# Kernel optimization log

Hardware: AMD Instinct MI355X
Metric: run time of the kernel (lower is better)

## Reference

```python
"""Two-layer hybrid decoder trunk with three parallel causal token mixers per layer.

Each layer: x <- x + W_out( sum_i sigmoid(g_i) * P_i( mixer_i(...) * silu(z_i) ) ), where
h = RMSNorm(x) feeds ONE combined input projection whose columns are partitioned into
  A: multi-scale retention (RetNet, chunkwise-recurrent form, QK-norm + rotary, per-head norm)
  B: stick-breaking attention (no softmax, no positions, strictly causal, 128-query blocks)
  C: S5-style complex-diagonal SSM (groups of 16 channels -> 64-dim complex state, ZOH,
     associative scan), output Re(C h) + D u followed by a GLU
  plus each branch's SiLU gate path and the three per-channel merge-gate logits.
Input x: (BATCH, SEQ, D_MODEL) float32. Per-layer parameters are stacked on a leading DEPTH axis.
Output: (BATCH, SEQ, D_MODEL).
"""
import math
import jax, jax.numpy as jnp
from jax import lax

D_MODEL = 1024
BATCH = 16
SEQ = 2048
DEPTH = 2

RET_HEADS = 4
RET_QK_W = D_MODEL // 2
RET_V_W = D_MODEL
RET_QK_DIM = RET_QK_W // RET_HEADS
RET_V_DIM = RET_V_W // RET_HEADS
RET_CHUNK = 128
ROPE_BASE = 10000.0
SB_HEADS = 8
SB_W = D_MODEL // 2
SB_HEAD_DIM = SB_W // SB_HEADS
SB_BLOCK = 128
SSM_W = D_MODEL // 2
SSM_GROUP = 16
SSM_GROUPS = SSM_W // SSM_GROUP
SSM_STATE = 64
DT_MIN = 1e-3
DT_MAX = 1e-1

EPS = 1e-6
IN_SIZES = (RET_QK_W, RET_QK_W, RET_V_W, RET_V_W,
            SB_W, SB_W, SB_W, SB_W,
            SSM_W, SSM_W,
            D_MODEL, D_MODEL, D_MODEL)
IN_W = sum(IN_SIZES)


F32 = jnp.float32


def rmsnorm(t, g):
    tf = t.astype(F32)
    return tf * lax.rsqrt(jnp.mean(tf * tf, axis=-1, keepdims=True) + EPS) * g.astype(F32)


def rope(t, cos, sin):
    half = t.shape[-1] // 2
    t1, t2 = t[..., :half], t[..., half:]
    return jnp.concatenate([t1 * cos - t2 * sin, t2 * cos + t1 * sin], axis=-1)


def retention(q, k, v, q_norm, k_norm, out_norm, cos, sin):
    B_, S_ = q.shape[:2]
    q = rope(rmsnorm(q, q_norm), cos, sin)
    k = rope(rmsnorm(k, k_norm), cos, sin) * (RET_QK_DIM ** -0.5)
    v = v.astype(F32)
    n = S_ // RET_CHUNK
    qc = q.reshape(B_, n, RET_CHUNK, RET_HEADS, RET_QK_DIM)
    kc = k.reshape(B_, n, RET_CHUNK, RET_HEADS, RET_QK_DIM)
    vc = v.reshape(B_, n, RET_CHUNK, RET_HEADS, RET_V_DIM)
    log_gamma = jnp.log1p(-jnp.exp2(-5.0 - jnp.arange(RET_HEADS, dtype=F32)))
    idx = jnp.arange(RET_CHUNK, dtype=F32)
    rel = idx[:, None] - idx[None, :]
    decay = jnp.where(rel >= 0, jnp.exp(jnp.maximum(rel, 0.0)[None] * log_gamma[:, None, None]), 0.0)
    scores = jnp.einsum('bnihd,bnjhd->bnhij', qc, kc) * decay[None, None]
    inner = jnp.einsum('bnhij,bnjhe->bnihe', scores, vc)
    k_decay = jnp.exp((RET_CHUNK - 1 - idx)[:, None] * log_gamma[None])
    q_decay = jnp.exp((idx + 1)[:, None] * log_gamma[None])
    chunk_kv = jnp.einsum('bnjhd,bnjhe->nbhde', kc * k_decay[:, :, None], vc)
    chunk_decay = jnp.exp(RET_CHUNK * log_gamma)[None, :, None, None]

    def step(state, kv):
        return state * chunk_decay + kv, state

    _, prev = lax.scan(step, jnp.zeros_like(chunk_kv[0]), chunk_kv)
    cross = jnp.einsum('bnihd,nbhde->bnihe', qc * q_decay[:, :, None], prev)
    out = (inner + cross).reshape(B_, S_, RET_HEADS, RET_V_DIM)
    out = rmsnorm(out, out_norm.reshape(RET_HEADS, RET_V_DIM))
    return out.reshape(B_, S_, RET_V_W)


def stick_breaking(q, k, v, q_norm, k_norm):
    B_, S_ = q.shape[:2]
    q = rmsnorm(q, q_norm)
    k = rmsnorm(k, k_norm)
    v = v.astype(F32)
    scale = SB_HEAD_DIM ** -0.5
    outs = []
    for blk in range(S_ // SB_BLOCK):
        start = blk * SB_BLOCK
        end = start + SB_BLOCK
        z = jnp.einsum('bqhd,bkhd->bhqk', q[:, start:end], k[:, :end]) * scale
        t_idx = start + jnp.arange(SB_BLOCK)
        s_idx = jnp.arange(end)
        causal = s_idx[None, :] < t_idx[:, None]
        log_keep = jnp.where(causal, jax.nn.log_sigmoid(-z), 0.0)
        after = lax.cumsum(log_keep, axis=3, reverse=True) - log_keep
        w = jnp.where(causal, jnp.exp(jax.nn.log_sigmoid(z) + after), 0.0)
        outs.append(jnp.einsum('bhqk,bkhd->bqhd', w, v[:, :end]))
    return jnp.concatenate(outs, axis=1).reshape(B_, S_, SB_W)


def _ssm_combine(left, right):
    a1r, a1i, b1r, b1i = left
    a2r, a2i, b2r, b2i = right
    return (a2r * a1r - a2i * a1i,
            a2r * a1i + a2i * a1r,
            a2r * b1r - a2i * b1i + b2r,
            a2r * b1i + a2i * b1r + b2i)


def s5_ssm(u, a_re, a_im, log_dt, b_re, b_im, c_re, c_im, d_skip, w_glu, b_glu):
    B_, S_ = u.shape[:2]
    u = u.astype(F32)
    ug = jnp.swapaxes(u.reshape(B_, S_, SSM_GROUPS, SSM_GROUP), 0, 1)
    a_re = a_re.astype(F32)
    a_im = a_im.astype(F32)
    dt = jnp.exp(log_dt.astype(F32))[:, None]
    mag = jnp.exp(dt * a_re)
    ab_re = mag * jnp.cos(dt * a_im)
    ab_im = mag * jnp.sin(dt * a_im)
    den = a_re * a_re + a_im * a_im
    nr = ab_re - 1.0
    coef_re = (nr * a_re + ab_im * a_im) / den
    coef_im = (ab_im * a_re - nr * a_im) / den
    b_re = b_re.astype(F32)
    b_im = b_im.astype(F32)
    bb_re = coef_re[..., None] * b_re - coef_im[..., None] * b_im
    bb_im = coef_re[..., None] * b_im + coef_im[..., None] * b_re
    bu_re = jnp.einsum('sbgm,gpm->sbgp', ug, bb_re)
    bu_im = jnp.einsum('sbgm,gpm->sbgp', ug, bb_im)
    a_seq_re = jnp.broadcast_to(ab_re[None, None], (S_, 1, SSM_GROUPS, SSM_STATE))
    a_seq_im = jnp.broadcast_to(ab_im[None, None], (S_, 1, SSM_GROUPS, SSM_STATE))
    _, _, h_re, h_im = lax.associative_scan(_ssm_combine, (a_seq_re, a_seq_im, bu_re, bu_im), axis=0)
    y = (jnp.einsum('sbgp,gmp->sbgm', h_re, c_re.astype(F32))
         - jnp.einsum('sbgp,gmp->sbgm', h_im, c_im.astype(F32)))
    y = jnp.swapaxes(y, 0, 1).reshape(B_, S_, SSM_W) + d_skip.astype(F32) * u
    y = jax.nn.gelu(y)
    return y * jax.nn.sigmoid(y @ w_glu.astype(F32) + b_glu.astype(F32))


def hybrid_layer(x, norm_g, w_in, ret_q_norm, ret_k_norm, ret_out_norm, sb_q_norm, sb_k_norm,
                 ssm_a_re, ssm_a_im, ssm_log_dt, ssm_b_re, ssm_b_im, ssm_c_re, ssm_c_im,
                 ssm_d, ssm_w_glu, ssm_b_glu, proj_a, proj_b, proj_c, w_out, cos, sin):
    B_, S_, _ = x.shape
    h = rmsnorm(x, norm_g).astype(x.dtype)
    proj = h @ w_in
    points = []
    acc = 0
    for sz in IN_SIZES[:-1]:
        acc += sz
        points.append(acc)
    (rq, rk, rv, rz, sq, sk, sv, sz_, cu, cz, ga, gb, gc) = jnp.split(proj, points, axis=-1)
    y_a = retention(rq.reshape(B_, S_, RET_HEADS, RET_QK_DIM),
                    rk.reshape(B_, S_, RET_HEADS, RET_QK_DIM),
                    rv.reshape(B_, S_, RET_HEADS, RET_V_DIM),
                    ret_q_norm, ret_k_norm, ret_out_norm, cos, sin) * jax.nn.silu(rz.astype(F32))
    y_b = stick_breaking(sq.reshape(B_, S_, SB_HEADS, SB_HEAD_DIM),
                         sk.reshape(B_, S_, SB_HEADS, SB_HEAD_DIM),
                         sv.reshape(B_, S_, SB_HEADS, SB_HEAD_DIM),
                         sb_q_norm, sb_k_norm) * jax.nn.silu(sz_.astype(F32))
    y_c = s5_ssm(cu, ssm_a_re, ssm_a_im, ssm_log_dt, ssm_b_re, ssm_b_im, ssm_c_re, ssm_c_im,
                 ssm_d, ssm_w_glu, ssm_b_glu) * jax.nn.silu(cz.astype(F32))
    merged = (jax.nn.sigmoid(ga.astype(F32)) * (y_a @ proj_a.astype(F32))
              + jax.nn.sigmoid(gb.astype(F32)) * (y_b @ proj_b.astype(F32))
              + jax.nn.sigmoid(gc.astype(F32)) * (y_c @ proj_c.astype(F32)))
    return x + (merged @ w_out.astype(F32)).astype(x.dtype)


def setup_inputs(seed: int = 0) -> dict:
    key = jax.random.key(seed)
    ks = jax.random.split(key, 24)
    L = DEPTH

    def nrm(k, shape, std):
        return jax.random.normal(k, shape, F32) * std

    def gain(k, shape):
        return 1.0 + 0.05 * jax.random.normal(k, shape, F32)

    n_idx = jnp.arange(SSM_STATE, dtype=F32)
    a_re = -0.5 + 0.01 * jax.random.normal(ks[8], (L, SSM_GROUPS, SSM_STATE), F32)
    a_im = math.pi * n_idx + 0.01 * jax.random.normal(ks[9], (L, SSM_GROUPS, SSM_STATE), F32)
    log_dt = jax.random.uniform(ks[10], (L, SSM_GROUPS), F32, math.log(DT_MIN), math.log(DT_MAX))
    return {
        "x": jax.random.normal(ks[0], (BATCH, SEQ, D_MODEL), F32),
        "norm_g": gain(ks[1], (L, D_MODEL)),
        "w_in": nrm(ks[2], (L, D_MODEL, IN_W), D_MODEL ** -0.5),
        "ret_q_norm": gain(ks[3], (L, RET_QK_DIM)),
        "ret_k_norm": gain(ks[4], (L, RET_QK_DIM)),
        "ret_out_norm": gain(ks[5], (L, RET_V_W)),
        "sb_q_norm": gain(ks[6], (L, SB_HEAD_DIM)),
        "sb_k_norm": gain(ks[7], (L, SB_HEAD_DIM)),
        "ssm_a_re": a_re,
        "ssm_a_im": a_im,
        "ssm_log_dt": log_dt,
        "ssm_b_re": nrm(ks[11], (L, SSM_GROUPS, SSM_STATE, SSM_GROUP), (2 * SSM_GROUP) ** -0.5),
        "ssm_b_im": nrm(ks[12], (L, SSM_GROUPS, SSM_STATE, SSM_GROUP), (2 * SSM_GROUP) ** -0.5),
        "ssm_c_re": nrm(ks[13], (L, SSM_GROUPS, SSM_GROUP, SSM_STATE), SSM_STATE ** -0.5),
        "ssm_c_im": nrm(ks[14], (L, SSM_GROUPS, SSM_GROUP, SSM_STATE), SSM_STATE ** -0.5),
        "ssm_d": nrm(ks[15], (L, SSM_W), 1.0),
        "ssm_w_glu": nrm(ks[16], (L, SSM_W, SSM_W), SSM_W ** -0.5),
        "ssm_b_glu": nrm(ks[17], (L, SSM_W), 0.01),
        "proj_a": nrm(ks[18], (L, RET_V_W, D_MODEL), RET_V_W ** -0.5),
        "proj_b": nrm(ks[19], (L, SB_W, D_MODEL), SB_W ** -0.5),
        "proj_c": nrm(ks[20], (L, SSM_W, D_MODEL), SSM_W ** -0.5),
        "w_out": nrm(ks[21], (L, D_MODEL, D_MODEL), D_MODEL ** -0.5),
    }


def reference(x, norm_g, w_in, ret_q_norm, ret_k_norm, ret_out_norm, sb_q_norm, sb_k_norm,
              ssm_a_re, ssm_a_im, ssm_log_dt, ssm_b_re, ssm_b_im, ssm_c_re, ssm_c_im,
              ssm_d, ssm_w_glu, ssm_b_glu, proj_a, proj_b, proj_c, w_out):
    S_ = x.shape[1]
    half = RET_QK_DIM // 2
    inv_freq = ROPE_BASE ** (-jnp.arange(half, dtype=F32) / half)
    ang = jnp.arange(S_, dtype=F32)[:, None] * inv_freq[None, :]
    cos = jnp.cos(ang)[:, None, :]
    sin = jnp.sin(ang)[:, None, :]
    for l in range(DEPTH):
        x = hybrid_layer(x, norm_g[l], w_in[l], ret_q_norm[l], ret_k_norm[l], ret_out_norm[l],
                         sb_q_norm[l], sb_k_norm[l], ssm_a_re[l], ssm_a_im[l], ssm_log_dt[l],
                         ssm_b_re[l], ssm_b_im[l], ssm_c_re[l], ssm_c_im[l], ssm_d[l],
                         ssm_w_glu[l], ssm_b_glu[l], proj_a[l], proj_b[l], proj_c[l], w_out[l],
                         cos, sin)
    return x
```

## Files before the change

kernel.hip:

```cpp
#include <hip/hip_runtime.h>
#include <hip/hip_cooperative_groups.h>
#include <cstdio>
#include <cstdint>
namespace cg = cooperative_groups;

typedef unsigned short bf16_t;
typedef short bf16x8 __attribute__((ext_vector_type(8)));
typedef short s16x4 __attribute__((ext_vector_type(4)));
typedef float f32x4 __attribute__((ext_vector_type(4)));
typedef float f32x16 __attribute__((ext_vector_type(16)));
typedef unsigned u32x4 __attribute__((ext_vector_type(4)));
#define DI __device__ __forceinline__
#define MFMA16(a, b, c) __builtin_amdgcn_mfma_f32_16x16x32_bf16((a), (b), (c), 0, 0, 0)
#define MFMA32(a, b, c) __builtin_amdgcn_mfma_f32_32x32x16_bf16((a), (b), (c), 0, 0, 0)

constexpr int DM = 1024, SEQ = 2048, HB = 8, TH = HB * SEQ  , PS = 7680  ;
constexpr float EPS = 1e-6f;
constexpr int C_RQ = 0, C_RK = 512, C_RZ = 1024, C_SQ = 2048, C_SK = 2560, C_SZ = 3072, C_CU = 3584, C_CZ = 4096, C_GA = 4608, C_GB = 5632, C_GC = 6656;
constexpr size_t W_IN_T = 0, W_GLU_T = 9437184, PA_T = 9699328, PB_T = 10747904, PC_T = 11272192, WO_T = 11796480, LAYER_W = 12845056;
constexpr size_t OFF_WT = 0;
constexpr size_t OFF_ROPE = 2 * LAYER_W * 2;
constexpr size_t OFF_H = OFF_ROPE + 2 * 2048 * 64 * 4;
constexpr size_t OFF_PROJ = OFF_H + (size_t)TH * 1024 * 2;
constexpr size_t OFF_RVT = OFF_PROJ + (size_t)TH * PS * 2;
// ... 38 lines not shown
  swap32(a.x, b.x); swap32(a.y, b.y);
  *(u32x4*)(p8 + h2 * 8) = u32x4{a.x, a.y, b.x, b.y};
}
DI void load32_pair(const bf16_t* p8, uint2& a, uint2& b, int h2) {
  const u32x4 v = *(const u32x4*)(p8 + h2 * 8);
  a.x = v[0]; a.y = v[1]; b.x = v[2]; b.y = v[3];
  swap32(a.x, b.x); swap32(a.y, b.y);
}
DI int crow(int reg, int h2) { return (reg & 3) + 8 * (reg >> 2) + 4 * h2; }
DI int tid_op() { int t = threadIdx.x; asm volatile("" : "+v"(t)); return t; }
struct Params;
DI unsigned char* ws_op(const Params& p);

constexpr int BK = 64;
DI int lds_byte2(int r, int c) { const int st = (r >> 4) * 2 + (c >> 5), ob = (r & 15) * 64 + (c & 31) * 2; return st * 1024 + (ob ^ (((ob >> 9) & 1) << 5)); }
DI void stage_rc2(int b, int& R, int& C) { const int st = b >> 10, sb = b & 1023, swz = sb ^ (((sb >> 9) & 1) << 5); R = (st >> 1) * 16 + (swz >> 6); C = (st & 1) * 32 + ((swz & 63) >> 1); }
#define WAIT_VM0() asm volatile("s_waitcnt vmcnt(0)" ::: "memory")
template <bool SWAP, int NJ>
DI void gemm_core(const bf16_t* __restrict__ A, int lda, const bf16_t* __restrict__ Bt, int ldb, int K, f32x4 (&acc)[4][NJ], unsigned char* sm, bool pre = false) {
  const int tid = tid_op(), lane = tid & 63, wid = tid >> 6, wm = wid >> 1, wn = wid & 1, fr = lane & 15, fq = lane >> 4;
  int aoff[4], boff[NJ];
#pragma unroll
  for (int i = 0; i < 4; ++i) { int R, C; stage_rc2(wid * 1024 + i * 4096 + lane * 16, R, C); aoff[i] = R * lda + C; }
#pragma unroll
  for (int i = 0; i < NJ; ++i) { int R, C; stage_rc2(wid * 1024 + i * 4096 + lane * 16, R, C); boff[i] = R * ldb + C; }
  const int lo = (fr * 64 + fq * 16) ^ ((fr >> 3) << 5);
  const int nt = K / BK;
  if (!pre) {
    __syncthreads();
#pragma unroll
    for (int i = 0; i < 4; ++i) __builtin_amdgcn_global_load_lds((const unsigned*)(A + aoff[i]), (__attribute__((address_space(3))) unsigned*)(sm + wid * 1024 + i * 4096), 16, 0, 0);
#pragma unroll
    for (int i = 0; i < NJ; ++i) __builtin_amdgcn_global_load_lds((const unsigned*)(Bt + boff[i]), (__attribute__((address_space(3))) unsigned*)(sm + 16384 + wid * 1024 + i * 4096), 16, 0, 0);
  }
  WAIT_VM0();
  __syncthreads();
  for (int t = 0; t < nt; ++t) {
    unsigned char* cur = sm + (t & 1) * 32768;
    unsigned char* nxt = sm + ((t & 1) ^ 1) * 32768;
    if (t + 1 < nt) {
      const int ko = (t + 1) * BK;
#pragma unroll
      for (int i = 0; i < 4; ++i) __builtin_amdgcn_global_load_lds((const unsigned*)(A + aoff[i] + ko), (__attribute__((address_space(3))) unsigned*)(nxt + wid * 1024 + i * 4096), 16, 0, 0);
#pragma unroll
      for (int i = 0; i < NJ; ++i) __builtin_amdgcn_global_load_lds((const unsigned*)(Bt + boff[i] + ko), (__attribute__((address_space(3))) unsigned*)(nxt + 16384 + wid * 1024 + i * 4096), 16, 0, 0);
    }
    bf16x8 af[2][4], bfr[2][NJ];
#pragma unroll
    for (int ks = 0; ks < 2; ++ks) {
#pragma unroll
      for (int i = 0; i < 4; ++i) af[ks][i] = *(const bf16x8*)(cur + ((wm * 4 + i) * 2 + ks) * 1024 + lo);
#pragma unroll
      for (int j = 0; j < NJ; ++j) bfr[ks][j] = *(const bf16x8*)(cur + 16384 + ((wn * NJ + j) * 2 + ks) * 1024 + lo);
      __builtin_amdgcn_sched_barrier(0);
    }
#pragma unroll
    for (int ks = 0; ks < 2; ++ks) {
#pragma unroll
      for (int i = 0; i < 4; ++i)
#pragma unroll
        for (int j = 0; j < NJ; ++j) acc[i][j] = SWAP ? MFMA16(bfr[ks][j], af[ks][i], acc[i][j]) : MFMA16(af[ks][i], bfr[ks][j], acc[i][j]);
      __builtin_amdgcn_sched_barrier(0);
    }
    WAIT_VM0();
    __syncthreads();
  }
}

DI void gemm_issue0(const bf16_t* __restrict__ A, int lda, const bf16_t* __restrict__ Bt, int ldb, unsigned char* sm) {
  const int tid = tid_op(), lane = tid & 63, wid = tid >> 6;
#pragma unroll
  for (int i = 0; i < 4; ++i) {
    int R, C; stage_rc2(wid * 1024 + i * 4096 + lane * 16, R, C);
    __builtin_amdgcn_global_load_lds((const unsigned*)(A + R * lda + C), (__attribute__((address_space(3))) unsigned*)(sm + wid * 1024 + i * 4096), 16, 0, 0);
    __builtin_amdgcn_global_load_lds((const unsigned*)(Bt + R * ldb + C), (__attribute__((address_space(3))) unsigned*)(sm + 16384 + wid * 1024 + i * 4096), 16, 0, 0);
  }
}
template <bool SWAP>
DI void gemm_core256(const bf16_t* __restrict__ A, int lda, const bf16_t* __restrict__ Bt, int ldb, int K, f32x4 (&acc)[8][4], unsigned char* sm) {
  const int tid = tid_op(), lane = tid & 63, wid = tid >> 6, wm = wid >> 1, wn = wid & 1, fr = lane & 15, fq = lane >> 4;
  int aoff[4], boff[2];
#pragma unroll
  for (int i = 0; i < 4; ++i) { const int b = wid * 1024 + i * 4096 + lane * 16, R = b >> 6, c = ((b >> 4) & 3) ^ ((-(R >> 2)) & 3); aoff[i] = R * lda + c * 8; }
#pragma unroll
  for (int i = 0; i < 2; ++i) { const int b = wid * 1024 + i * 4096 + lane * 16, R = b >> 6, c = ((b >> 4) & 3) ^ ((-(R >> 2)) & 3); boff[i] = R * ldb + c * 8; }
  const int lo = fr * 64 + ((fq ^ ((-(fr >> 2)) & 3)) << 4);
  const int nt = K / 32;
  __syncthreads();
#pragma unroll
  for (int i = 0; i < 4; ++i) __builtin_amdgcn_global_load_lds((const unsigned*)(A + aoff[i]), (__attribute__((address_space(3))) unsigned*)(sm + wid * 1024 + i * 4096), 16, 0, 0);
#pragma unroll
  for (int i = 0; i < 2; ++i) __builtin_amdgcn_global_load_lds((const unsigned*)(Bt + boff[i]), (__attribute__((address_space(3))) unsigned*)(sm + 16384 + wid * 1024 + i * 4096), 16, 0, 0);
  WAIT_VM0();
  __syncthreads();
  for (int t = 0; t < nt; ++t) {
    unsigned char* cur = sm + (t & 1) * 24576;
    unsigned char* nxt = sm + ((t & 1) ^ 1) * 24576;
    if (t + 1 < nt) {
      const int ko = (t + 1) * 32;
#pragma unroll
      for (int i = 0; i < 4; ++i) __builtin_amdgcn_global_load_lds((const unsigned*)(A + aoff[i] + ko), (__attribute__((address_space(3))) unsigned*)(nxt + wid * 1024 + i * 4096), 16, 0, 0);
#pragma unroll
      for (int i = 0; i < 2; ++i) __builtin_amdgcn_global_load_lds((const unsigned*)(Bt + boff[i] + ko), (__attribute__((address_space(3))) unsigned*)(nxt + 16384 + wid * 1024 + i * 4096), 16, 0, 0);
    }
    bf16x8 af[8], bfr[4];
#pragma unroll
    for (int i = 0; i < 8; ++i) af[i] = *(const bf16x8*)(cur + (wm * 8 + i) * 1024 + lo);
#pragma unroll
    for (int j = 0; j < 4; ++j) bfr[j] = *(const bf16x8*)(cur + 16384 + (wn * 4 + j) * 1024 + lo);
    __builtin_amdgcn_sched_barrier(0);
#pragma unroll
    for (int i = 0; i < 8; ++i)
#pragma unroll
      for (int j = 0; j < 4; ++j) acc[i][j] = SWAP ? MFMA16(bfr[j], af[i], acc[i][j]) : MFMA16(af[i], bfr[j], acc[i][j]);
    __builtin_amdgcn_sched_barrier(0);
    WAIT_VM0();
    __syncthreads();
  }
}
DI void zero_acc8(f32x4 (&acc)[8][4]) {
#pragma unroll
  for (int i = 0; i < 8; ++i)
#pragma unroll
    for (int j = 0; j < 4; ++j) acc[i][j] = f32x4{0.f, 0.f, 0.f, 0.f};
}
template <int NJ>
DI void zero_acc(f32x4 (&acc)[4][NJ]) {
#pragma unroll
  for (int i = 0; i < 4; ++i)
#pragma unroll
    for (int j = 0; j < NJ; ++j) acc[i][j] = f32x4{0.f, 0.f, 0.f, 0.f};
}

DI void transpose_tile(const float* __restrict__ W, int K, int N, bf16_t* __restrict__ WT, int tile, float* sm) {
  const int tid = tid_op();
  const int ntn = N >> 6, kt = tile / ntn, nt = tile % ntn;
  __syncthreads();
#pragma unroll
  for (int i = 0; i < 4; ++i) {
    int idx = tid + i * 256, row = idx >> 4, c4 = (idx & 15) * 4;
    float4 v = *(const float4*)(W + (size_t)(kt * 64 + row) * N + nt * 64 + c4);
    sm[row * 65 + c4 + 0] = v.x; sm[row * 65 + c4 + 1] = v.y; sm[row * 65 + c4 + 2] = v.z; sm[row * 65 + c4 + 3] = v.w;
  }
  __syncthreads();
  const int n = tid >> 2, kq = (tid & 3) * 16;
  unsigned pk[8];
#pragma unroll
  for (int i = 0; i < 8; ++i) pk[i] = pack2(sm[(kq + 2 * i) * 65 + n], sm[(kq + 2 * i + 1) * 65 + n]);
  uint4* dst = (uint4*)(WT + (size_t)(nt * 64 + n) * K + kt * 64 + kq);
  dst[0] = uint4{pk[0], pk[1], pk[2], pk[3]};
  dst[1] = uint4{pk[4], pk[5], pk[6], pk[7]};
}

DI void ssm_tables(const Params& p, int layer, int g, float* sm) {
  float* pwr = sm; float* pwi = pwr + 33 * 64; float* bbr = pwi + 33 * 64; float* bbi = bbr + 1024; float* cr = bbi + 1024; float* ci = cr + 1024;
  const int tid = tid_op(), gi = layer * 32 + g;
  unsigned char* tb = ws_op(p) + OFF_SSMT + (size_t)gi * SSMT_STRIDE;
  __syncthreads();
  if (tid < 64) {
    const float a_re = p.in[8][gi * 64 + tid], a_im = p.in[9][gi * 64 + tid];
    const float dt = expf(p.in[10][gi]);
    const float mag = expf(dt * a_re);
    const float abr = mag * cosf(dt * a_im), abi = mag * sinf(dt * a_im);
    const float den = a_re * a_re + a_im * a_im, nr = abr - 1.0f;
    const float cfr = (nr * a_re + abi * a_im) / den, cfi = (abi * a_re - nr * a_im) / den;
    const float* bre = p.in[11] + ((size_t)gi * 64 + tid) * 16;
    const float* bim = p.in[12] + ((size_t)gi * 64 + tid) * 16;
    for (int m = 0; m < 16; ++m) { const float br = bre[m], bi = bim[m]; bbr[tid * 16 + m] = cfr * br - cfi * bi; bbi[tid * 16 + m] = cfr * bi + cfi * br; }
    float pr = 1.0f, pi = 0.0f;
    for (int t = 0; t <= 32; ++t) { pwr[t * 64 + tid] = pr; pwi[t * 64 + tid] = pi; const float nr2 = pr * abr - pi * abi, ni2 = pr * abi + pi * abr; pr = nr2; pi = ni2; }
    float* a32 = (float*)(tb + SSMT_A32);
    a32[tid] = pwr[32 * 64 + tid]; a32[64 + tid] = pwi[32 * 64 + tid];
  }
  for (int idx = tid; idx < 1024; idx += 256) { cr[idx] = p.in[13][(size_t)gi * 1024 + idx]; ci[idx] = p.in[14][(size_t)gi * 1024 + idx]; }
  __syncthreads();
  bf16_t* KT = (bf16_t*)(tb + SSMT_KT); bf16_t* P = (bf16_t*)(tb + SSMT_P); bf16_t* Q = (bf16_t*)(tb + SSMT_Q);
  for (int idx = tid; idx < 33 * 256; idx += 256) {
    const int t1 = idx >> 8, m = (idx >> 4) & 15, mp = idx & 15;
    float acc = 0.f;
    if (t1 > 0) {
      const int t = t1 - 1;
      for (int q = 0; q < 64; ++q) {
        const float ar = pwr[t * 64 + q], ai = pwi[t * 64 + q], br = bbr[q * 16 + mp], bi = bbi[q * 16 + mp];
        acc += cr[m * 64 + q] * (ar * br - ai * bi) - ci[m * 64 + q] * (ar * bi + ai * br);
      }
    }
    KT[idx] = f2bf(acc);
  }
  for (int idx = tid; idx < 128 * 512; idx += 256) {
    const int pp = idx >> 9, k = idx & 511, j = k >> 4, mp = k & 15, q = pp & 63, e = 31 - j;
    const float ar = pwr[e * 64 + q], ai = pwi[e * 64 + q], br = bbr[q * 16 + mp], bi = bbi[q * 16 + mp];
    P[idx] = f2bf(pp < 64 ? (ar * br - ai * bi) : (ar * bi + ai * br));
  }
  for (int idx = tid; idx < 512 * 128; idx += 256) {
    const int row = idx >> 7, pp = idx & 127, i = row >> 4, m = row & 15, q = pp & 63;
    const float ar = pwr[(i + 1) * 64 + q], ai = pwi[(i + 1) * 64 + q], c_r = cr[m * 64 + q], c_i = ci[m * 64 + q];
    Q[idx] = f2bf(pp < 64 ? (c_r * ar - c_i * ai) : (-c_r * ai - c_i * ar));
  }
}

DI void phase_prologue(const Params& p, unsigned char* smem) {
  float* sm = (float*)smem;
  bf16_t* wt = (bf16_t*)(ws_op(p) + OFF_WT);
  const int NT = 2 * 3136 + 512 + 64;
  for (int tt = (int)blockIdx.x; tt < NT; tt += gridDim.x) {
    const int t = tt - 64;
    if (t < 0) ssm_tables(p, tt >> 5, tt & 31, sm);
    else if (t < 2 * 3136) {
      const int layer = t / 3136; int r = t % 3136;
      bf16_t* wl = wt + (size_t)layer * LAYER_W;
      if (r < 2304) transpose_tile(p.in[2] + (size_t)layer * 1024 * 9216, 1024, 9216, wl + W_IN_T, r, sm);
      else if (r < 2368) transpose_tile(p.in[16] + (size_t)layer * 512 * 512, 512, 512, wl + W_GLU_T, r - 2304, sm);
      else if (r < 2624) transpose_tile(p.in[18] + (size_t)layer * 1024 * 1024, 1024, 1024, wl + PA_T, r - 2368, sm);
      else if (r < 2752) transpose_tile(p.in[19] + (size_t)layer * 512 * 1024, 512, 1024, wl + PB_T, r - 2624, sm);
      else if (r < 2880) transpose_tile(p.in[20] + (size_t)layer * 512 * 1024, 512, 1024, wl + PC_T, r - 2752, sm);
      else transpose_tile(p.in[21] + (size_t)layer * 1024 * 1024, 1024, 1024, wl + WO_T, r - 2880, sm);
    } else {
      const int idx = (t - 2 * 3136) * 256 + tid_op();
      const int pos = idx >> 6, i = idx & 63;
      const float inv = exp2f(-(float)i * (13.287712379549449f / 64.0f));
      const float ang = (float)pos * inv;
      float* cosT = (float*)(ws_op(p) + OFF_ROPE); float* sinT = cosT + 2048 * 64;
      cosT[idx] = cosf(ang); sinT[idx] = sinf(ang);
    }
  }
}

DI void phase_norm(const Params& p, int layer, int half) {
  const float* xin = (layer == 0 ? p.in[0] : p.out) + (size_t)half * TH * DM;
  const float* g = p.in[1] + layer * DM;
  bf16_t* h = (bf16_t*)(ws_op(p) + OFF_H);
  const int tid_ = tid_op(), lane = tid_ & 63, wave = tid_ >> 6;
  for (int row = (int)blockIdx.x * 4 + wave; row < TH; row += gridDim.x * 4) {
    const float* xr = xin + (size_t)row * DM;
    float4 v[4]; float ss = 0.f;
#pragma unroll
    for (int i = 0; i < 4; ++i) { v[i] = *(const float4*)(xr + (i >> 1) * 512 + lane * 8 + (i & 1) * 4); ss += v[i].x * v[i].x + v[i].y * v[i].y + v[i].z * v[i].z + v[i].w * v[i].w; }
#pragma unroll
    for (int o = 32; o >= 1; o >>= 1) ss += shx(ss, o, lane);
    const float rstd = rsqrtf(ss * (1.0f / 1024.0f) + EPS);
#pragma unroll
    for (int i2 = 0; i2 < 2; ++i2) {
      const int c0 = i2 * 512 + lane * 8;
      const float4 ga = *(const float4*)(g + c0), gb = *(const float4*)(g + c0 + 4);
      const float4 va = v[2 * i2], vb = v[2 * i2 + 1];
      u32x4 o4;
      o4[0] = pack2(va.x * rstd * ga.x, va.y * rstd * ga.y); o4[1] = pack2(va.z * rstd * ga.z, va.w * rstd * ga.w);
      o4[2] = pack2(vb.x * rstd * gb.x, vb.y * rstd * gb.y); o4[3] = pack2(vb.z * rstd * gb.z, vb.w * rstd * gb.w);
      *(u32x4*)(h + (size_t)row * DM + c0) = o4;
    }
  }
}

DI void phase_inproj(const Params& p, int layer, unsigned char* smem) {
  const bf16_t* h = (const bf16_t*)(ws_op(p) + OFF_H);
  const bf16_t* WinT = (const bf16_t*)(ws_op(p) + OFF_WT) + (size_t)layer * LAYER_W + W_IN_T;
  bf16_t* proj = (bf16_t*)(ws_op(p) + OFF_PROJ);
  bf16_t* rvt = (bf16_t*)(ws_op(p) + OFF_RVT);
  bf16_t* svt = (bf16_t*)(ws_op(p) + OFF_SVT);
  const int tid_ = tid_op(), lane = tid_ & 63, wave = tid_ >> 6, wm = wave >> 1, wn = wave & 1;
  bool pre = false;
  for (int t = (int)blockIdx.x; t < 128 * 72; t += gridDim.x) {
    const int mt = t / 72, nt = t % 72, m0 = mt * 128, n0 = nt * 128;
    f32x4 acc[4][4]; zero_acc<4>(acc);
    const bool isrv = (n0 >= 1024 && n0 < 2048), issv = (n0 >= 4096 && n0 < 4608);
    const int tn = t + (int)gridDim.x;
    const bool chain = (tn < 128 * 72) && (isrv || issv || n0 >= 1024);
    const bf16_t* An = h + (size_t)((tn / 72) * 128) * DM; const bf16_t* Bn = WinT + (size_t)((tn % 72) * 128) * DM;
    if (isrv || issv) {
      gemm_core<false, 4>(h + (size_t)m0 * DM, DM, WinT + (size_t)n0 * DM, DM, DM, acc, smem, pre);
      pre = chain;
      if (chain) gemm_issue0(An, DM, Bn, DM, smem);
#pragma unroll
      for (int i = 0; i < 4; i += 2)
#pragma unroll
        for (int j = 0; j < 4; ++j) {
          const int mb = m0 + wm * 64 + i * 16, n = n0 + wn * 64 + j * 16 + (lane & 15);
          const int bl = mb >> 11, s = mb & 2047;
          uint2 oa, ob;
          oa.x = pack2(acc[i][j][0], acc[i][j][1]); oa.y = pack2(acc[i][j][2], acc[i][j][3]);
          ob.x = pack2(acc[i + 1][j][0], acc[i + 1][j][1]); ob.y = pack2(acc[i + 1][j][2], acc[i + 1][j][3]);
          bf16_t* rowp;
          if (isrv) { const int c = n - 1024, hh = c >> 8, dv = c & 255; rowp = rvt + ((size_t)((bl * 4 + hh) * 256 + dv)) * 2048 + s; }
          else { const int c = n - 4096, hh = c >> 6, dv = c & 63; rowp = svt + ((size_t)((bl * 8 + hh) * 64 + dv)) * 2048 + s; }
          store16_pair(rowp, oa, ob, lane >> 4);
        }
    } else {
      gemm_core<true, 4>(h + (size_t)m0 * DM, DM, WinT + (size_t)n0 * DM, DM, DM, acc, smem, pre);
      pre = chain;
      if (chain) gemm_issue0(An, DM, Bn, DM, smem);
      const int shift = (n0 >= 2048 ? 1024 : 0) + (n0 >= 4608 ? 512 : 0);
      const int fr = lane & 15, kq = lane >> 4;
      if (n0 >= 3072 && n0 < 4096) {
        const bool isq = n0 < 3584;
        const float* gain = (isq ? p.in[6] : p.in[7]) + layer * 64;
#pragma unroll
        for (int i = 0; i < 4; ++i) {
          float ss = 0.f;
#pragma unroll
          for (int j = 0; j < 4; ++j) ss += acc[i][j][0] * acc[i][j][0] + acc[i][j][1] * acc[i][j][1] + acc[i][j][2] * acc[i][j][2] + acc[i][j][3] * acc[i][j][3];
          ss += shx(ss, 16, lane); ss += shx(ss, 32, lane);
          const float rs = rsqrtf(ss * (1.0f / 64.0f) + EPS) * (isq ? 0.125f : 1.0f);
#pragma unroll
          for (int j = 0; j < 4; ++j) { const float4 g4 = *(const float4*)(gain + j * 16 + kq * 4); acc[i][j][0] *= rs * g4.x; acc[i][j][1] *= rs * g4.y; acc[i][j][2] *= rs * g4.z; acc[i][j][3] *= rs * g4.w; }
        }
      } else if (n0 < 1024) {
        const bool isq = n0 < 512;
        const int hk = (n0 & 511) >> 7;
        const float* gain = (isq ? p.in[3] : p.in[4]) + layer * 128 + wn * 64;
        float* xv = (float*)smem;
        float* ssx = (float*)(smem + 65600);
        const float* cosT = (const float*)(ws_op(p) + OFF_ROPE); const float* sinT = cosT + 2048 * 64;
        float ssp[4];
#pragma unroll
        for (int i = 0; i < 4; ++i) {
          float ss = 0.f;
#pragma unroll
          for (int j = 0; j < 4; ++j) ss += acc[i][j][0] * acc[i][j][0] + acc[i][j][1] * acc[i][j][1] + acc[i][j][2] * acc[i][j][2] + acc[i][j][3] * acc[i][j][3];
          ss += shx(ss, 16, lane); ss += shx(ss, 32, lane);
          ssp[i] = ss;
          if (kq == 0) ssx[wave * 64 + i * 16 + fr] = ss;
        }
        __syncthreads();
#pragma unroll
        for (int i = 0; i < 4; ++i) {
          const float rs = rsqrtf((ssp[i] + ssx[(wave ^ 1) * 64 + i * 16 + fr]) * (1.0f / 128.0f) + EPS);
#pragma unroll
          for (int j = 0; j < 4; ++j) {
            const float4 g4 = *(const float4*)(gain + j * 16 + kq * 4);
            acc[i][j][0] *= rs * g4.x; acc[i][j][1] *= rs * g4.y; acc[i][j][2] *= rs * g4.z; acc[i][j][3] *= rs * g4.w;
#pragma unroll
            for (int r = 0; r < 4; ++r) xv[wave * 4096 + ((i * 4 + j) * 4 + r) * 64 + lane] = acc[i][j][r];
          }
        }
        __syncthreads();
        const float sgn = wn ? 1.0f : -1.0f, ksc = isq ? 1.0f : 0.08838834764831845f;
        const float lg2k = log2f(1.0f - exp2f(-5.0f - (float)hk));
#pragma unroll
        for (int i = 0; i < 4; ++i) {
          const int m = m0 + wm * 64 + i * 16 + fr, pos = m & 2047;
          const float kd = exp2f((float)(127 - (pos & 127)) * lg2k);
          bf16_t* kdst = (bf16_t*)(ws_op(p) + OFF_KDT) + ((size_t)(((m >> 11) * 4 + hk) * 128 + wn * 64)) * 2048 + pos;
#pragma unroll
          for (int j = 0; j < 4; ++j) {
            const float4 c4 = *(const float4*)(cosT + pos * 64 + j * 16 + kq * 4), s4 = *(const float4*)(sinT + pos * 64 + j * 16 + kq * 4);
            const float cc[4] = {c4.x, c4.y, c4.z, c4.w}, sn[4] = {s4.x, s4.y, s4.z, s4.w};
#pragma unroll
            for (int r = 0; r < 4; ++r) {
              const float other = xv[(wave ^ 1) * 4096 + ((i * 4 + j) * 4 + r) * 64 + lane];
              const float o = (acc[i][j][r] * cc[r] + sgn * other * sn[r]) * ksc;
              acc[i][j][r] = o;
              if (!isq) kdst[(size_t)(j * 16 + kq * 4 + r) * 2048] = f2bf(o * kd);
            }
          }
#pragma unroll
          for (int j = 0; j < 4; j += 2) {
            uint2 oa, ob;
            oa.x = pack2(acc[i][j][0], acc[i][j][1]); oa.y = pack2(acc[i][j][2], acc[i][j][3]);
            ob.x = pack2(acc[i][j + 1][0], acc[i][j + 1][1]); ob.y = pack2(acc[i][j + 1][2], acc[i][j + 1][3]);
            store16_pair(proj + (size_t)m * PS + n0 + wn * 64 + j * 16, oa, ob, kq);
          }
        }
        continue;
      }
#pragma unroll
      for (int i = 0; i < 4; ++i)
#pragma unroll
        for (int j = 0; j < 4; j += 2) {
          const int m = m0 + wm * 64 + i * 16 + (lane & 15);
          uint2 oa, ob;
          oa.x = pack2(acc[i][j][0], acc[i][j][1]); oa.y = pack2(acc[i][j][2], acc[i][j][3]);
          ob.x = pack2(acc[i][j + 1][0], acc[i][j + 1][1]); ob.y = pack2(acc[i][j + 1][2], acc[i][j + 1][3]);
          store16_pair(proj + (size_t)m * PS + n0 - shift + wn * 64 + j * 16, oa, ob, lane >> 4);
        }
    }
  }
}

DI bf16x8 pack_frag(const f32x16& x, int s) {
  u32x4 p;
  asm volatile("v_cvt_pk_bf16_f32 %0, %4, %5\n\tv_cvt_pk_bf16_f32 %1, %6, %7\n\tv_cvt_pk_bf16_f32 %2, %8, %9\n\tv_cvt_pk_bf16_f32 %3, %10, %11\n\ts_nop 1"
               : "=&v"(p[0]), "=&v"(p[1]), "=&v"(p[2]), "=&v"(p[3])
               : "v"(x[8 * s]), "v"(x[8 * s + 1]), "v"(x[8 * s + 2]), "v"(x[8 * s + 3]), "v"(x[8 * s + 4]), "v"(x[8 * s + 5]), "v"(x[8 * s + 6]), "v"(x[8 * s + 7]));
  return __builtin_bit_cast(bf16x8, p);
}

DI void sb_item(const Params& p, int b, int h, int qi, unsigned char* smem) {
  bf16_t* Ks = (bf16_t*)smem;
  bf16_t* Vt = Ks + 128 * 72;
  const bf16_t* proj = (const bf16_t*)(ws_op(p) + OFF_PROJ);
  const bf16_t* svt = (const bf16_t*)(ws_op(p) + OFF_SVT);
  bf16_t* yb = (bf16_t*)(ws_op(p) + OFF_YB);
  const int tid = tid_op(), lane = tid & 63, wave = tid >> 6, r = lane & 31, h2 = lane >> 5;
  const int qpos = qi * 128 + wave * 32 + r;
  const size_t mq = (size_t)b * 2048 + qpos;
  bf16x8 qf[4];
#pragma unroll
  for (int ks = 0; ks < 4; ++ks) qf[ks] = *(const bf16x8*)(proj + mq * PS + C_SQ + h * 64 + ks * 16 + h2 * 8);
  f32x16 o[2];
#pragma unroll
  for (int i = 0; i < 16; ++i) { o[0][i] = 0.f; o[1][i] = 0.f; }
  float carry = 1.0f;
  u32x4 pk[4], pv[4];
#pragma unroll
  for (int i = 0; i < 4; ++i) {
    const int c = tid + i * 256;
    pk[i] = *(const u32x4*)(proj + ((size_t)b * 2048 + qi * 128 + (c >> 3)) * PS + C_SK + h * 64 + (c & 7) * 8);
    pv[i] = *(const u32x4*)(svt + ((size_t)((b * 8 + h) * 64 + (c >> 4))) * 2048 + qi * 128 + (c & 15) * 8);
  }
  for (int kb = qi; kb >= 0; --kb) {
    __syncthreads();
    if (kb != qi) { const volatile int* vote = (const volatile int*)(smem + 65568); if (vote[0] & vote[1] & vote[2] & vote[3]) break; }
#pragma unroll
    for (int i = 0; i < 4; ++i) {
      const int c = tid + i * 256;
      *(u32x4*)(Ks + (c >> 3) * 72 + (c & 7) * 8) = pk[i];
      *(u32x4*)(Vt + (c >> 4) * 136 + (c & 15) * 8) = pv[i];
    }
    __syncthreads();
    if (kb > 0) {
#pragma unroll
      for (int i = 0; i < 4; ++i) {
        const int c = tid + i * 256;
        pk[i] = *(const u32x4*)(proj + ((size_t)b * 2048 + (kb - 1) * 128 + (c >> 3)) * PS + C_SK + h * 64 + (c & 7) * 8);
        pv[i] = *(const u32x4*)(svt + ((size_t)((b * 8 + h) * 64 + (c >> 4))) * 2048 + (kb - 1) * 128 + (c & 15) * 8);
      }
    }
    const bool diag = (kb == qi);
    for (int kt = 3; kt >= 0; --kt) {
      f32x16 s;
#pragma unroll
      for (int i = 0; i < 16; ++i) s[i] = 0.f;
#pragma unroll
      for (int ks = 0; ks < 4; ++ks) { bf16x8 kf = *(const bf16x8*)(Ks + (kt * 32 + r) * 72 + ks * 16 + h2 * 8); s = MFMA32(kf, qf[ks], s); }
      const int keybase = kb * 128 + kt * 32 + 4 * h2;
      float kp[16];
#pragma unroll
      for (int reg = 0; reg < 16; ++reg) {
        kp[reg] = __builtin_amdgcn_rcpf(1.0f + __expf(s[reg]));
        if (diag) { const int key = keybase + (reg & 3) + 8 * (reg >> 2); kp[reg] = (key < qpos) ? kp[reg] : 1.0f; }
      }
      float G[4], Gp[4], off[4];
#pragma unroll
      for (int g = 0; g < 4; ++g) { G[g] = (kp[4 * g] * kp[4 * g + 1]) * (kp[4 * g + 2] * kp[4 * g + 3]); Gp[g] = shx(G[g], 32, lane); }
      const float T0 = G[0] * Gp[0], T1 = G[1] * Gp[1], T2 = G[2] * Gp[2], T3 = G[3] * Gp[3];
      const float st2 = T3, st1 = T3 * T2, st0 = st1 * T1, total = st0 * T0;
      off[3] = carry; off[2] = carry * st2; off[1] = carry * st1; off[0] = carry * st0;
      if (h2 == 0) { off[0] *= Gp[0]; off[1] *= Gp[1]; off[2] *= Gp[2]; off[3] *= Gp[3]; }
      f32x16 w;
#pragma unroll
      for (int g = 0; g < 4; ++g) {
        float e = off[g];
#pragma unroll
        for (int i = 3; i >= 0; --i) {
          const int reg = 4 * g + i;
          w[reg] = (1.0f - kp[reg]) * e;
          e *= kp[reg];
        }
      }
      carry *= total;
#pragma unroll
      for (int sidx = 0; sidx < 2; ++sidx) {
        const bf16x8 pf = pack_frag(w, sidx);
#pragma unroll
        for (int dt = 0; dt < 2; ++dt) {
          const bf16_t* vp = Vt + (dt * 32 + r) * 136 + kt * 32 + 16 * sidx + 4 * h2;
          const s16x4 lo = *(const s16x4*)vp, hi = *(const s16x4*)(vp + 8);
          const bf16x8 vf = __builtin_shufflevector(lo, hi, 0, 1, 2, 3, 4, 5, 6, 7);
          o[dt] = MFMA32(vf, pf, o[dt]);
        }
      }
    }
    { const int alld = __all(carry < 1e-37f); if (lane == 0) ((volatile int*)(smem + 65568))[wave] = alld ? 1 : 0; }
  }
#pragma unroll
  for (int dt = 0; dt < 2; ++dt)
#pragma unroll
    for (int gp = 0; gp < 4; gp += 2) {
      uint2 zq[2], oq[2];
      load32_pair(proj + mq * PS + C_SZ + h * 64 + dt * 32 + 8 * gp, zq[0], zq[1], h2);
#pragma unroll
      for (int q = 0; q < 2; ++q) {
        const int g = gp + q; const uint2 zz = zq[q];
        const float z0 = bf2f((bf16_t)(zz.x & 0xffff)), z1 = bf2f((bf16_t)(zz.x >> 16)), z2 = bf2f((bf16_t)(zz.y & 0xffff)), z3 = bf2f((bf16_t)(zz.y >> 16));
        oq[q].x = pack2(o[dt][4 * g] * siluf_(z0), o[dt][4 * g + 1] * siluf_(z1)); oq[q].y = pack2(o[dt][4 * g + 2] * siluf_(z2), o[dt][4 * g + 3] * siluf_(z3));
      }
      store32_pair(yb + mq * 512 + h * 64 + dt * 32 + 8 * gp, oq[0], oq[1], h2);
    }
}

DI void ret_item(const Params& p, int b, int h, int es, int part, unsigned char* smem) {
  bf16_t* Ks = (bf16_t*)smem;
  bf16_t* Vt = Ks + 64 * 136;
  bf16_t* St = Vt + 64 * 136;
  const bf16_t* proj = (const bf16_t*)(ws_op(p) + OFF_PROJ);
  const bf16_t* rvt = (const bf16_t*)(ws_op(p) + OFF_RVT);
  const bf16_t* kdt = (const bf16_t*)(ws_op(p) + OFF_KDT);
  bf16_t* ya = (bf16_t*)(ws_op(p) + OFF_YA);
  float* ssq = (float*)(ws_op(p) + OFF_SSQ);
  const int tid = tid_op(), lane = tid & 63, wave = tid >> 6, r = lane & 31, h2 = lane >> 5;
  const float lg2 = log2f(1.0f - exp2f(-5.0f - (float)h));
  const float cdec = exp2f(128.0f * lg2);
  const int il = wave * 32 + r;
  const float qdec = exp2f((float)(il + 1) * lg2);
  f32x16 st[2];
#pragma unroll
  for (int i = 0; i < 16; ++i) { st[0][i] = 0.f; st[1][i] = 0.f; }
  const size_t vrow0 = (size_t)((b * 4 + h) * 256 + es * 64);
  const size_t krow = (size_t)((b * 4 + h) * 128 + wave * 32 + r);
  const int srow = tid >> 4, skc = (tid & 15) * 8;
  if (part) {
    for (int n = 0; n < 8; ++n) {
      bf16x8 kdf[8];
// ... 452 lines not shown
```

Before: 3.429 ms.

## Split SSM tables across blocks, prefetch transpose tiles, simplify norm and rope stores

The SSM table build for each group is now split four ways across blocks, so 256 work items replace 64 serial ones. The weight-transpose loop software-prefetches the next tile's global loads into registers while the current tile is transposed through shared memory. The RMSNorm load/store layout changes to contiguous 4-wide per lane, and the rope epilogue writes 8-byte stores directly instead of paired 16-byte stores. These mainly target prologue latency and load imbalance, at the cost of recomputing the power tables four times per group and holding more registers.

```diff
diff --git a/kernel.hip b/kernel.hip
--- a/kernel.hip
+++ b/kernel.hip
@@ -214,7 +214,7 @@
   dst[1] = uint4{pk[4], pk[5], pk[6], pk[7]};
 }
 
-DI void ssm_tables(const Params& p, int layer, int g, float* sm) {
+DI void ssm_tables(const Params& p, int layer, int g, float* sm, int part, int nparts) {
   float* pwr = sm; float* pwi = pwr + 33 * 64; float* bbr = pwi + 33 * 64; float* bbi = bbr + 1024; float* cr = bbi + 1024; float* ci = cr + 1024;
   const int tid = tid_op(), gi = layer * 32 + g;
   unsigned char* tb = ws_op(p) + OFF_SSMT + (size_t)gi * SSMT_STRIDE;
@@ -232,12 +232,12 @@
     float pr = 1.0f, pi = 0.0f;
     for (int t = 0; t <= 32; ++t) { pwr[t * 64 + tid] = pr; pwi[t * 64 + tid] = pi; const float nr2 = pr * abr - pi * abi, ni2 = pr * abi + pi * abr; pr = nr2; pi = ni2; }
     float* a32 = (float*)(tb + SSMT_A32);
-    a32[tid] = pwr[32 * 64 + tid]; a32[64 + tid] = pwi[32 * 64 + tid];
+    if (part == 0) { a32[tid] = pwr[32 * 64 + tid]; a32[64 + tid] = pwi[32 * 64 + tid]; }
   }
   for (int idx = tid; idx < 1024; idx += 256) { cr[idx] = p.in[13][(size_t)gi * 1024 + idx]; ci[idx] = p.in[14][(size_t)gi * 1024 + idx]; }
   __syncthreads();
   bf16_t* KT = (bf16_t*)(tb + SSMT_KT); bf16_t* P = (bf16_t*)(tb + SSMT_P); bf16_t* Q = (bf16_t*)(tb + SSMT_Q);
-  for (int idx = tid; idx < 33 * 256; idx += 256) {
+  for (int idx = tid + part * 256; idx < 33 * 256; idx += 256 * nparts) {
     const int t1 = idx >> 8, m = (idx >> 4) & 15, mp = idx & 15;
     float acc = 0.f;
     if (t1 > 0) {
@@ -249,42 +249,75 @@
     }
     KT[idx] = f2bf(acc);
   }
-  for (int idx = tid; idx < 128 * 512; idx += 256) {
+  for (int idx = tid + part * 256; idx < 128 * 512; idx += 256 * nparts) {
     const int pp = idx >> 9, k = idx & 511, j = k >> 4, mp = k & 15, q = pp & 63, e = 31 - j;
     const float ar = pwr[e * 64 + q], ai = pwi[e * 64 + q], br = bbr[q * 16 + mp], bi = bbi[q * 16 + mp];
     P[idx] = f2bf(pp < 64 ? (ar * br - ai * bi) : (ar * bi + ai * br));
   }
-  for (int idx = tid; idx < 512 * 128; idx += 256) {
+  for (int idx = tid + part * 256; idx < 512 * 128; idx += 256 * nparts) {
     const int row = idx >> 7, pp = idx & 127, i = row >> 4, m = row & 15, q = pp & 63;
     const float ar = pwr[(i + 1) * 64 + q], ai = pwi[(i + 1) * 64 + q], c_r = cr[m * 64 + q], c_i = ci[m * 64 + q];
     Q[idx] = f2bf(pp < 64 ? (c_r * ar - c_i * ai) : (-c_r * ai - c_i * ar));
   }
 }
 
+struct TrTask { const float* W; bf16_t* WT; int K, N, tile; };
+DI TrTask tr_resolve(const Params& p, int u) {
+  const int layer = u / 3136, r = u % 3136;
+  bf16_t* wl = (bf16_t*)(ws_op(p) + OFF_WT) + (size_t)layer * LAYER_W;
+  TrTask t;
+  if (r < 2304) { t.W = p.in[2] + (size_t)layer * 1024 * 9216; t.K = 1024; t.N = 9216; t.WT = wl + W_IN_T; t.tile = r; }
+  else if (r < 2368) { t.W = p.in[16] + (size_t)layer * 512 * 512; t.K = 512; t.N = 512; t.WT = wl + W_GLU_T; t.tile = r - 2304; }
+  else if (r < 2624) { t.W = p.in[18] + (size_t)layer * 1024 * 1024; t.K = 1024; t.N = 1024; t.WT = wl + PA_T; t.tile = r - 2368; }
+  else if (r < 2752) { t.W = p.in[19] + (size_t)layer * 512 * 1024; t.K = 512; t.N = 1024; t.WT = wl + PB_T; t.tile = r - 2624; }
+  else if (r < 2880) { t.W = p.in[20] + (size_t)layer * 512 * 1024; t.K = 512; t.N = 1024; t.WT = wl + PC_T; t.tile = r - 2752; }
+  else { t.W = p.in[21] + (size_t)layer * 1024 * 1024; t.K = 1024; t.N = 1024; t.WT = wl + WO_T; t.tile = r - 2880; }
+  return t;
+}
+DI void tr_load(const TrTask& t, int tid, f32x4 (&v)[4]) {
+  const int ntn = t.N >> 6, kt = t.tile / ntn, nt = t.tile % ntn;
+#pragma unroll
+  for (int i = 0; i < 4; ++i) { const int idx = tid + i * 256, row = idx >> 4, c4 = (idx & 15) * 4; v[i] = *(const f32x4*)(t.W + (size_t)(kt * 64 + row) * t.N + nt * 64 + c4); }
+}
+DI void tr_finish(const TrTask& t, int tid, const f32x4 (&v)[4], float* sm) {
+  const int ntn = t.N >> 6, kt = t.tile / ntn, nt = t.tile % ntn;
+  __syncthreads();
+#pragma unroll
+  for (int i = 0; i < 4; ++i) { const int idx = tid + i * 256, row = idx >> 4, c4 = (idx & 15) * 4; sm[row * 65 + c4 + 0] = v[i][0]; sm[row * 65 + c4 + 1] = v[i][1]; sm[row * 65 + c4 + 2] = v[i][2]; sm[row * 65 + c4 + 3] = v[i][3]; }
+  __syncthreads();
+  const int n = tid >> 2, kq = (tid & 3) * 16;
+  u32x4 lo, hi;
+#pragma unroll
+  for (int i = 0; i < 4; ++i) { lo[i] = pack2(sm[(kq + 2 * i) * 65 + n], sm[(kq + 2 * i + 1) * 65 + n]); hi[i] = pack2(sm[(kq + 8 + 2 * i) * 65 + n], sm[(kq + 9 + 2 * i) * 65 + n]); }
+  u32x4* dst = (u32x4*)(t.WT + (size_t)(nt * 64 + n) * t.K + kt * 64 + kq);
+  dst[0] = lo; dst[1] = hi;
+}
+
 DI void phase_prologue(const Params& p, unsigned char* smem) {
   float* sm = (float*)smem;
-  bf16_t* wt = (bf16_t*)(ws_op(p) + OFF_WT);
-  const int NT = 2 * 3136 + 512 + 64;
-  for (int tt = (int)blockIdx.x; tt < NT; tt += gridDim.x) {
-    const int t = tt - 64;
-    if (t < 0) ssm_tables(p, tt >> 5, tt & 31, sm);
-    else if (t < 2 * 3136) {
-      const int layer = t / 3136; int r = t % 3136;
-      bf16_t* wl = wt + (size_t)layer * LAYER_W;
-      if (r < 2304) transpose_tile(p.in[2] + (size_t)layer * 1024 * 9216, 1024, 9216, wl + W_IN_T, r, sm);
-      else if (r < 2368) transpose_tile(p.in[16] + (size_t)layer * 512 * 512, 512, 512, wl + W_GLU_T, r - 2304, sm);
-      else if (r < 2624) transpose_tile(p.in[18] + (size_t)layer * 1024 * 1024, 1024, 1024, wl + PA_T, r - 2368, sm);
-      else if (r < 2752) transpose_tile(p.in[19] + (size_t)layer * 512 * 1024, 512, 1024, wl + PB_T, r - 2624, sm);
-      else if (r < 2880) transpose_tile(p.in[20] + (size_t)layer * 512 * 1024, 512, 1024, wl + PC_T, r - 2752, sm);
-      else transpose_tile(p.in[21] + (size_t)layer * 1024 * 1024, 1024, 1024, wl + WO_T, r - 2880, sm);
-    } else {
-      const int idx = (t - 2 * 3136) * 256 + tid_op();
-      const int pos = idx >> 6, i = idx & 63;
-      const float inv = exp2f(-(float)i * (13.287712379549449f / 64.0f));
-      const float ang = (float)pos * inv;
-      float* cosT = (float*)(ws_op(p) + OFF_ROPE); float* sinT = cosT + 2048 * 64;
-      cosT[idx] = cosf(ang); sinT[idx] = sinf(ang);
-    }
+  const int tid = tid_op();
+  const int G = (int)gridDim.x, bid = (int)blockIdx.x;
+  for (int q = bid; q < 256; q += G) ssm_tables(p, q >> 7, (q >> 2) & 31, sm, q & 3, 4);
+  {
+    int u = bid;
+    f32x4 cur[4], nxt[4];
+    if (u < 2 * 3136) { const TrTask t0 = tr_resolve(p, u); tr_load(t0, tid, cur); }
+    for (; u < 2 * 3136; u += G) {
+      const int un = u + G;
+      if (un < 2 * 3136) { const TrTask tn = tr_resolve(p, un); tr_load(tn, tid, nxt); }
+      const TrTask t = tr_resolve(p, u);
+      tr_finish(t, tid, cur, sm);
+#pragma unroll
+      for (int i = 0; i < 4; ++i) cur[i] = nxt[i];
+    }
+  }
+  for (int r = bid; r < 512; r += G) {
+    const int idx = r * 256 + tid;
+    const int pos = idx >> 6, i = idx & 63;
+    const float inv = exp2f(-(float)i * (13.287712379549449f / 64.0f));
+    const float ang = (float)pos * inv;
+    float* cosT = (float*)(ws_op(p) + OFF_ROPE); float* sinT = cosT + 2048 * 64;
+    cosT[idx] = cosf(ang); sinT[idx] = sinf(ang);
   }
 }
 
@@ -297,19 +330,15 @@
     const float* xr = xin + (size_t)row * DM;
     float4 v[4]; float ss = 0.f;
 #pragma unroll
-    for (int i = 0; i < 4; ++i) { v[i] = *(const float4*)(xr + (i >> 1) * 512 + lane * 8 + (i & 1) * 4); ss += v[i].x * v[i].x + v[i].y * v[i].y + v[i].z * v[i].z + v[i].w * v[i].w; }
+    for (int i = 0; i < 4; ++i) { v[i] = *(const float4*)(xr + i * 256 + lane * 4); ss += v[i].x * v[i].x + v[i].y * v[i].y + v[i].z * v[i].z + v[i].w * v[i].w; }
 #pragma unroll
     for (int o = 32; o >= 1; o >>= 1) ss += shx(ss, o, lane);
     const float rstd = rsqrtf(ss * (1.0f / 1024.0f) + EPS);
 #pragma unroll
-    for (int i2 = 0; i2 < 2; ++i2) {
-      const int c0 = i2 * 512 + lane * 8;
-      const float4 ga = *(const float4*)(g + c0), gb = *(const float4*)(g + c0 + 4);
-      const float4 va = v[2 * i2], vb = v[2 * i2 + 1];
-      u32x4 o4;
-      o4[0] = pack2(va.x * rstd * ga.x, va.y * rstd * ga.y); o4[1] = pack2(va.z * rstd * ga.z, va.w * rstd * ga.w);
-      o4[2] = pack2(vb.x * rstd * gb.x, vb.y * rstd * gb.y); o4[3] = pack2(vb.z * rstd * gb.z, vb.w * rstd * gb.w);
-      *(u32x4*)(h + (size_t)row * DM + c0) = o4;
+    for (int i = 0; i < 4; ++i) {
+      float4 g4 = *(const float4*)(g + i * 256 + lane * 4);
+      uint2 o2; o2.x = pack2(v[i].x * rstd * g4.x, v[i].y * rstd * g4.y); o2.y = pack2(v[i].z * rstd * g4.z, v[i].w * rstd * g4.w);
+      *(uint2*)(h + (size_t)row * DM + i * 256 + lane * 4) = o2;
     }
   }
 }
@@ -414,13 +443,8 @@
               acc[i][j][r] = o;
               if (!isq) kdst[(size_t)(j * 16 + kq * 4 + r) * 2048] = f2bf(o * kd);
             }
-          }
-#pragma unroll
-          for (int j = 0; j < 4; j += 2) {
-            uint2 oa, ob;
-            oa.x = pack2(acc[i][j][0], acc[i][j][1]); oa.y = pack2(acc[i][j][2], acc[i][j][3]);
-            ob.x = pack2(acc[i][j + 1][0], acc[i][j + 1][1]); ob.y = pack2(acc[i][j + 1][2], acc[i][j + 1][3]);
-            store16_pair(proj + (size_t)m * PS + n0 + wn * 64 + j * 16, oa, ob, kq);
+            uint2 o2; o2.x = pack2(acc[i][j][0], acc[i][j][1]); o2.y = pack2(acc[i][j][2], acc[i][j][3]);
+            *(uint2*)(proj + (size_t)m * PS + n0 + wn * 64 + j * 16 + kq * 4) = o2;
           }
         }
         continue;
```

New measurement: 3.419 ms. About the same (-0.3%).
